# Kernel optimization log

Hardware: AMD Instinct MI355X
Metric: run time of the kernel (lower is better)

The kernel has to match this reference:

```python
"""Hybrid bidirectional encoder trunk (Hymba-style parallel head groups), 2 layers, applied to two request batches with shared weights.

Each layer: h = RMSNorm(x); z = h @ w_in, whose columns are split into
  [q (8x64) | k (2x64) | v (2x64) | attention gate (512) | fourier input (512) | fourier gate (512)].
Mixer A: bidirectional sliding-window GQA (|i-j| <= 128), per-head learned sink logit, QK RMS-norm, rotary (theta 1e4), computed over banded 128-blocks.
Mixer B: FNet-style Fourier mixing in 4 channel groups of 128: Re(2-D DFT over (positions, group channels)), then a per-group linear map.
Each branch output is multiplied by SiLU(its gate); branch outputs are concatenated (512 + 512 = 1024) and passed through one output projection; residual add.

Inputs:  x_prompt (BATCH, SEQ, D_MODEL), x_sample (DEC_BATCH, DEC_SEQ, D_MODEL), stacked per-layer weights.
Outputs: (y_prompt (BATCH, SEQ, D_MODEL), y_sample (DEC_BATCH, DEC_SEQ, D_MODEL)).
"""
import jax, jax.numpy as jnp
from jax import lax

D_MODEL = 1024
BATCH = 4
SEQ = 4096
DEPTH = 2
DEC_BATCH = 8
DEC_SEQ = 4096

HEAD_DIM = 64
N_Q_HEADS = 8
N_KV_HEADS = 2
Q_PER_KV = N_Q_HEADS // N_KV_HEADS
ATTN_WIDTH = N_Q_HEADS * HEAD_DIM
KV_WIDTH = N_KV_HEADS * HEAD_DIM
FOURIER_WIDTH = D_MODEL - ATTN_WIDTH
N_FOURIER_GROUPS = 4
FOURIER_GROUP_DIM = FOURIER_WIDTH // N_FOURIER_GROUPS
MIX_WIDTH = ATTN_WIDTH + FOURIER_WIDTH
IN_WIDTH = ATTN_WIDTH + 2 * KV_WIDTH + ATTN_WIDTH + FOURIER_WIDTH + FOURIER_WIDTH
IN_SPLITS = (ATTN_WIDTH,
             ATTN_WIDTH + KV_WIDTH,
             ATTN_WIDTH + 2 * KV_WIDTH,
             2 * ATTN_WIDTH + 2 * KV_WIDTH,
             2 * ATTN_WIDTH + 2 * KV_WIDTH + FOURIER_WIDTH)
WINDOW = 128
BLOCK = 128
ROPE_THETA = 10000.0
EPS = 1e-6
NEG = -1e30


def rms_norm(x, gain):
    xf = x.astype(jnp.float32)
    xf = xf * lax.rsqrt(jnp.mean(xf * xf, axis=-1, keepdims=True) + EPS)
    return (xf * gain.astype(jnp.float32)).astype(x.dtype)


def rope(t):
    S = t.shape[1]
    half = HEAD_DIM // 2
    inv_freq = 1.0 / (ROPE_THETA ** (jnp.arange(half, dtype=jnp.float32) / half))
    ang = jnp.arange(S, dtype=jnp.float32)[:, None] * inv_freq[None, :]
    cos = jnp.cos(ang)[None, :, None, :]
    sin = jnp.sin(ang)[None, :, None, :]
    t1, t2 = t[..., :half], t[..., half:]
    return jnp.concatenate([t1 * cos - t2 * sin, t2 * cos + t1 * sin], axis=-1)


def banded_sink_attention(q, k, v, sink):
    B, S = q.shape[0], q.shape[1]
    nb = S // BLOCK
    qb = q.reshape(B, nb, BLOCK, N_KV_HEADS, Q_PER_KV, HEAD_DIM)
    pad = ((0, 0), (BLOCK, BLOCK), (0, 0), (0, 0))

    def bands(t):
        tb = jnp.pad(t, pad).reshape(B, nb + 2, BLOCK, N_KV_HEADS, HEAD_DIM)
        return jnp.concatenate([tb[:, :-2], tb[:, 1:-1], tb[:, 2:]], axis=2)

    kb, vb = bands(k), bands(v)
    s = jnp.einsum('bnqkgd,bnmkd->bnkgqm', qb, kb) * (HEAD_DIM ** -0.5)
    qi = jnp.arange(BLOCK)[:, None]
    mi = jnp.arange(3 * BLOCK)[None, :]
    rel = mi - BLOCK - qi
    key_pos = jnp.arange(nb)[:, None, None] * BLOCK + mi[None] - BLOCK
    valid = (jnp.abs(rel) <= WINDOW)[None] & (key_pos >= 0) & (key_pos < S)
    s = jnp.where(valid[None, :, None, None], s, NEG)
    sink_l = sink.astype(jnp.float32).reshape(N_KV_HEADS, Q_PER_KV)[None, None, :, :, None, None]
    m = jnp.maximum(jnp.max(s, axis=-1, keepdims=True), sink_l)
    p = jnp.exp(s - m)
    denom = jnp.sum(p, axis=-1, keepdims=True) + jnp.exp(sink_l - m)
    o = jnp.einsum('bnkgqm,bnmkd->bnqkgd', p / denom, vb)
    return o.reshape(B, S, ATTN_WIDTH)


def fourier_mix(u, w_lin):
    B, S = u.shape[0], u.shape[1]
    ug = u.astype(jnp.float32).reshape(B, S, N_FOURIER_GROUPS, FOURIER_GROUP_DIM)
    f = jnp.real(jnp.fft.fft2(ug, axes=(1, 3), norm='ortho'))
    out = jnp.einsum('bsgc,gcd->bsgd', f, w_lin.astype(jnp.float32))
    return out.reshape(B, S, FOURIER_WIDTH)


def hybrid_layer(x, g_norm, w_in, q_gain, k_gain, sink, w_four, w_out):
    B, S, _ = x.shape
    h = rms_norm(x, g_norm)
    z = h @ w_in
    q, k, v, g_attn, u, g_four = jnp.split(z, IN_SPLITS, axis=-1)
    q = rms_norm(q.reshape(B, S, N_Q_HEADS, HEAD_DIM), q_gain).astype(jnp.float32)
    k = rms_norm(k.reshape(B, S, N_KV_HEADS, HEAD_DIM), k_gain).astype(jnp.float32)
    v = v.reshape(B, S, N_KV_HEADS, HEAD_DIM).astype(jnp.float32)
    attn = banded_sink_attention(rope(q), rope(k), v, sink).astype(x.dtype)
    four = fourier_mix(u, w_four).astype(x.dtype)
    mixed = jnp.concatenate([jax.nn.silu(g_attn) * attn, jax.nn.silu(g_four) * four], axis=-1)
    return x + mixed @ w_out


def setup_inputs(seed: int = 0) -> dict:
    key = jax.random.key(seed)
    ks = jax.random.split(key, 9)
    f32 = jnp.float32
    x_prompt = jax.random.normal(ks[0], (BATCH, SEQ, D_MODEL), f32)
    x_sample = jax.random.normal(ks[1], (DEC_BATCH, DEC_SEQ, D_MODEL), f32)
    norm_gain = 1.0 + 0.02 * jax.random.normal(ks[2], (DEPTH, D_MODEL), f32)
    w_in = jax.random.normal(ks[3], (DEPTH, D_MODEL, IN_WIDTH), f32) * D_MODEL ** -0.5
    q_norm_gain = 1.0 + 0.02 * jax.random.normal(ks[4], (DEPTH, HEAD_DIM), f32)
    k_norm_gain = 1.0 + 0.02 * jax.random.normal(ks[5], (DEPTH, HEAD_DIM), f32)
    sink_logit = 0.5 * jax.random.normal(ks[6], (DEPTH, N_Q_HEADS), f32)
    w_fourier = jax.random.normal(ks[7], (DEPTH, N_FOURIER_GROUPS, FOURIER_GROUP_DIM, FOURIER_GROUP_DIM), f32) * FOURIER_GROUP_DIM ** -0.5
    w_out = jax.random.normal(ks[8], (DEPTH, MIX_WIDTH, D_MODEL), f32) * MIX_WIDTH ** -0.5
    return {'x_prompt': x_prompt, 'x_sample': x_sample, 'norm_gain': norm_gain, 'w_in': w_in,
            'q_norm_gain': q_norm_gain, 'k_norm_gain': k_norm_gain, 'sink_logit': sink_logit,
            'w_fourier': w_fourier, 'w_out': w_out}


def reference(x_prompt, x_sample, norm_gain, w_in, q_norm_gain, k_norm_gain, sink_logit, w_fourier, w_out):
    y_prompt = x_prompt
    y_sample = x_sample
    for l in range(DEPTH):
        params = (norm_gain[l], w_in[l], q_norm_gain[l], k_norm_gain[l], sink_logit[l], w_fourier[l], w_out[l])
        y_prompt = hybrid_layer(y_prompt, *params)
        y_sample = hybrid_layer(y_sample, *params)
    return (y_prompt, y_sample)
```

## Files before the change

### kernel.hip

```cpp
#include <hip/hip_runtime.h>
#include <cstdio>
#include <cstdint>

#define LAS __attribute__((address_space(3)))
typedef _Float16 f16;
typedef _Float16 f16x8 __attribute__((ext_vector_type(8)));
typedef _Float16 f16x4 __attribute__((ext_vector_type(4)));
typedef _Float16 f16x2 __attribute__((ext_vector_type(2)));
typedef float f32x4 __attribute__((ext_vector_type(4)));
typedef float f32x2 __attribute__((ext_vector_type(2)));
typedef unsigned u32x4 __attribute__((ext_vector_type(4)));
typedef unsigned u32x2 __attribute__((ext_vector_type(2)));

constexpr int SEQ = 4096, NBATCH = 12, MROWS = NBATCH * SEQ  , DM = 1024, INW = 2304, N1 = 2816;
constexpr int ROWS_PROMPT = 4 * SEQ;
constexpr float EPS = 1e-6f;
constexpr float LOG2E = 1.4426950408889634f;
constexpr int NTHREADS = 512;
constexpr int LDS_RS = 152 * 1024 + 256;
constexpr int LDS_BYTES = LDS_RS + 9 * 256 * 2;
constexpr int LDS_MISC = 152 * 1024;
constexpr int LDS_TAB = 128 * 1024;

constexpr size_t SZ_XH = (size_t)MROWS * 1024 * 2, SZ_Q = (size_t)MROWS * 512 * 2, SZ_KV = (size_t)MROWS * 128 * 2;
// ... 251 lines not shown
            for (int n = 0; n < 2; ++n) {
                cs[n] = *(const f32x4*)(ropeC + pos0 * 32 + 8 * fq + 4 * n); sn[n] = *(const f32x4*)(ropeS + pos0 * 32 + 8 * fq + 4 * n);
                c16[n] = *(const f32x4*)(rot + 8 * fq + 4 * n); s16[n] = *(const f32x4*)(rot + 32 + 8 * fq + 4 * n);
            }
#pragma unroll
            for (int ai = 0; ai < 2; ++ai) {
                if (ai == 1) {
#pragma unroll
                    for (int k = 0; k < 5; ++k)
#pragma unroll
                        for (int n = 0; n < 2; ++n) { const f32x4 c2 = cs[n] * c16[n] - sn[n] * s16[n]; sn[n] = sn[n] * c16[n] + cs[n] * s16[n]; cs[n] = c2; }
                }
#pragma unroll
                for (int m = 0; m < 4; ++m) {
                    const int row = row0 + ai * 128 + m * 16;
                    const float rs = rsv[ai * 4 + m];
                    float v[2][8];
#pragma unroll
                    for (int bj = 0; bj < 2; ++bj)
#pragma unroll
                        for (int e = 0; e < 8; ++e) v[bj][e] = acc[ai][bj][m][e >> 2][e & 3] * rs;
                    float ss = 0.f;
#pragma unroll
                    for (int bj = 0; bj < 2; ++bj)
#pragma unroll
                        for (int e = 0; e < 8; ++e) ss += v[bj][e] * v[bj][e];
                    ss += __shfl_xor(ss, 16); ss += __shfl_xor(ss, 32);
                    const float rn = __builtin_amdgcn_rsqf(ss * (1.0f / 64.0f) + EPS);
                    float o0[8], o1[8];
#pragma unroll
                    for (int e = 0; e < 8; ++e) {
                        const float cc = cs[e >> 2][e & 3], sv = sn[e >> 2][e & 3];
                        const float q0 = v[0][e] * rn * gv[0][e >> 2][e & 3], q1 = v[1][e] * rn * gv[1][e >> 2][e & 3];
                        o0[e] = (q0 * cc - q1 * sv) * oscale; o1[e] = (q1 * cc + q0 * sv) * oscale;
                    }
                    f16* p = (pn <= 1) ? Q + (size_t)row * 512 + (pn * 4 + wc) * 64 + 8 * fq : K + (size_t)row * 128 + wc * 64 + 8 * fq;
                    *(u32x4*)p = pack8(o0); *(u32x4*)(p + 32) = pack8(o1);
                    if (m < 3) {
#pragma unroll
                        for (int n = 0; n < 2; ++n) { const f32x4 c2 = cs[n] * c16[n] - sn[n] * s16[n]; sn[n] = sn[n] * c16[n] + cs[n] * s16[n]; cs[n] = c2; }
                    }
                }
            }
        } else {
#pragma unroll
            for (int ai = 0; ai < 2; ++ai)
#pragma unroll
                for (int m = 0; m < 4; ++m) {
                    const int row = row0 + ai * 128 + m * 16;
                    const float rs = rsv[ai * 4 + m];
                    float v[2][8];
#pragma unroll
                    for (int bj = 0; bj < 2; ++bj)
#pragma unroll
                        for (int e = 0; e < 8; ++e) v[bj][e] = acc[ai][bj][m][e >> 2][e & 3] * rs;
                    if (pn == 2) {
                        f16* p = V + (size_t)row * 128 + (wc - 2) * 64 + 8 * fq; *(u32x4*)p = pack8(v[0]); *(u32x4*)(p + 32) = pack8(v[1]);
                    } else if (pn <= 4) {
#pragma unroll
                        for (int bj = 0; bj < 2; ++bj)
#pragma unroll
                            for (int e = 0; e < 8; ++e) v[bj][e] = silu_f(v[bj][e]);
                        f16* p = GA + (size_t)row * 512 + (pn - 3) * 256 + wc * 64 + 8 * fq;
                        *(u32x4*)p = pack8(v[0]); *(u32x4*)(p + 32) = pack8(v[1]);
                    } else if (pn <= 6) {
#pragma unroll
                        for (int bj = 0; bj < 2; ++bj)
#pragma unroll
                            for (int e = 0; e < 8; ++e) v[bj][e] = silu_f(v[bj][e]);
                        const int gq = 2 * (pn - 5) + (wc >> 1), cg8 = 8 * (wc & 1) + fq;
                        f16* p = GF + ((size_t)(((row >> 12) * 4 + gq) * 16 + cg8) * 4096 + (row & 4095)) * 8;
                        *(u32x4*)p = pack8(v[0]); *(u32x4*)(p + (size_t)4 * 4096 * 8) = pack8(v[1]);
                    } else {
                        const int cg8 = 8 * (wc & 1) + fq;
                        f16* p = Z + (((size_t)(((row >> 12) * 4 + (pn - 7)) * 16 + cg8) * 4096 + (row & 4095)) * 2 + (wc >> 1)) * 8;
                        *(u32x4*)p = pack8(v[0]); *(u32x4*)(p + (size_t)4 * 4096 * 16) = pack8(v[1]);
                    }
                }
        }
    }
};

struct Epi2 {
    const float* __restrict__ xp; const float* __restrict__ xs; float* __restrict__ out; f16* XH; float* __restrict__ SS; int layer;
    __device__ __forceinline__ void prepare(LAS unsigned char*, const pg8::StaticOrder&, int) const {}
    __device__ __forceinline__ void operator()(const f32x4 (&acc)[2][2][4][2], const pg8::Unit& u, int, LAS unsigned char*, int wr, int wc, int fr_, int fq_) const {
        int fr = fr_, fq = fq_; asm volatile("" : "+v"(fr), "+v"(fq));
        const int row0 = u.pm * 256 + wr * 64 + fr, col0 = u.pn * 256 + wc * 64 + 8 * fq;
        if (layer == 0) {
#pragma unroll
            for (int ai = 0; ai < 2; ++ai) {
                f16x8 xh[4][2];
#pragma unroll
                for (int m = 0; m < 4; ++m)
#pragma unroll
                    for (int bj = 0; bj < 2; ++bj) xh[m][bj] = *(const f16x8*)(XH + (size_t)(row0 + ai * 128 + m * 16) * DM + col0 + bj * 32);
#pragma unroll
                for (int m = 0; m < 4; ++m) {
                    const int row = row0 + ai * 128 + m * 16;
                    float ss = 0.f;
#pragma unroll
                    for (int bj = 0; bj < 2; ++bj) {
                        f16x8 hv;
#pragma unroll
                        for (int e = 0; e < 8; ++e) { hv[e] = (f16)((float)xh[m][bj][e] + acc[ai][bj][m][e >> 2][e & 3]); const float tr = (float)hv[e]; ss += tr * tr; }
                        *(f16x8*)(XH + (size_t)row * DM + col0 + bj * 32) = hv;
                    }
                    ss += __shfl_xor(ss, 16); ss += __shfl_xor(ss, 32);
                    if (fq == 0) SS[(size_t)row * 16 + u.pn * 4 + wc] = ss;
                }
            }
        } else {
            f16x8 xh[2][4][2];
#pragma unroll
            for (int ai = 0; ai < 2; ++ai)
#pragma unroll
                for (int m = 0; m < 4; ++m)
#pragma unroll
                    for (int bj = 0; bj < 2; ++bj) xh[ai][m][bj] = *(const f16x8*)(XH + (size_t)(row0 + ai * 128 + m * 16) * DM + col0 + bj * 32);
#pragma unroll
            for (int ai = 0; ai < 2; ++ai)
#pragma unroll
                for (int m = 0; m < 4; ++m) {
                    float* dst = out + (size_t)(row0 + ai * 128 + m * 16) * DM + col0;
#pragma unroll
                    for (int bj = 0; bj < 2; ++bj) {
                        f32x4 x0, x1;
#pragma unroll
                        for (int e = 0; e < 4; ++e) { x0[e] = (float)xh[ai][m][bj][e] + acc[ai][bj][m][0][e]; x1[e] = (float)xh[ai][m][bj][4 + e] + acc[ai][bj][m][1][e]; }
                        *(f32x4*)(dst + bj * 32) = x0; *(f32x4*)(dst + bj * 32 + 4) = x1;
                    }
                }
        }
    }
};

__device__ void p0_mmat(const Args& a, LAS unsigned char* lds) {
    LAS float* ct = (LAS float*)lds; LAS float* st = ct + 128;
    int tid_ = threadIdx.x; asm volatile("" : "+v"(tid_)); const int tid = tid_;
    if (tid < 128) { float s, c; sincospif((float)tid * (1.0f / 64.0f), &s, &c); ct[tid] = c; st[tid] = s; }
    __syncthreads();
    float* MM = (float*)(a.ws + WS_MM);
    const int total = 2 * 4 * 128 * 64;
    for (int idx = blockIdx.x * NTHREADS + tid; idx < total; idx += gridDim.x * NTHREADS) {
        const int d4 = idx & 63, cp = (idx >> 6) & 127, lg = idx >> 13;
        const float* W = a.w_four + (size_t)lg * 128 * 128 + 4 * (d4 & 31);
        const LAS float* tb = (d4 < 32) ? ct : st;
        f32x4 acc = {0.f, 0.f, 0.f, 0.f};
#pragma unroll 8
        for (int c = 0; c < 128; ++c) acc += *(const f32x4*)(W + c * 128) * tb[(cp * c) & 127];
        *(f32x4*)(MM + ((size_t)(lg * 128 + cp) * 256 + 4 * d4)) = acc * 0.08838834764831845f;
    }
    __syncthreads();
}
__device__ void p0_rope(const Args& a) {
    float* rc = (float*)(a.ws + WS_ROPE); float* rsn = rc + 4096 * 32;
    for (int idx = blockIdx.x * NTHREADS + threadIdx.x; idx < 4096 * 32; idx += gridDim.x * NTHREADS) {
        const int i = idx & 31, pos = idx >> 5;
        const float inv_freq = 1.0f / powf(10000.0f, (float)i * (1.0f / 32.0f));
        const float ang = (float)pos * inv_freq;
        float s, c; sincosf(ang, &s, &c);
        rc[idx] = c; rsn[idx] = s;
    }
    if (blockIdx.x == 0 && threadIdx.x < 64) {
        float* rot = (float*)(a.ws + WS_ROT);
        const int i = threadIdx.x & 31, step = (threadIdx.x < 32) ? 16 : 128;
        const float inv_freq = 1.0f / powf(10000.0f, (float)i * (1.0f / 32.0f));
        float s, c; sincosf((float)step * inv_freq, &s, &c);
        rot[(threadIdx.x < 32 ? 0 : 64) + i] = c; rot[(threadIdx.x < 32 ? 32 : 96) + i] = s;
    }
}
__device__ void p0_xconv(const Args& a) {
    f16* XH = (f16*)(a.ws + WS_XH); float* SS = (float*)(a.ws + WS_SS);
    int tid_ = threadIdx.x; asm volatile("" : "+v"(tid_));
    const int lane = tid_ & 63, wv = tid_ >> 6;
    const int nwv = (int)gridDim.x * 8;
    for (int row0 = (int)blockIdx.x * 8 + wv; row0 < MROWS; row0 += 4 * nwv) {
        f32x4 v[4][4];
#pragma unroll
        for (int r = 0; r < 4; ++r) {
            const int row = row0 + r * nwv;
            if (row < MROWS) {
                const float* src = (row < ROWS_PROMPT) ? a.x_prompt + (size_t)row * DM : a.x_sample + (size_t)(row - ROWS_PROMPT) * DM;
#pragma unroll
                for (int i = 0; i < 4; ++i) v[r][i] = __builtin_nontemporal_load((const f32x4*)(src + i * 256 + lane * 4));
            }
        }
#pragma unroll
        for (int r = 0; r < 4; ++r) {
            const int row = row0 + r * nwv;
            if (row < MROWS) {
                float ss = 0.f;
#pragma unroll
                for (int i = 0; i < 4; ++i) {
                    const f32x4 x = v[r][i];
                    ss += (x[0] * x[0] + x[1] * x[1]) + (x[2] * x[2] + x[3] * x[3]);
                    f16x4 h; h[0] = (f16)x[0]; h[1] = (f16)x[1]; h[2] = (f16)x[2]; h[3] = (f16)x[3];
                    *(f16x4*)(XH + (size_t)row * DM + i * 256 + lane * 4) = h;
                }
#pragma unroll
                for (int o = 1; o < 64; o <<= 1) ss += __shfl_xor(ss, o);
                if (lane < 16) SS[(size_t)row * 16 + lane] = (lane == 0) ? ss : 0.f;
            }
        }
    }
}
__device__ void p_weights_plain(const Args& a) {
    int tid_ = threadIdx.x; asm volatile("" : "+v"(tid_)); const int tid = tid_;
    const int cq = tid & 63, rq = tid >> 6;
    const int lc0 = 4 * cq;
    const int rho0 = 128 * ((lc0 >> 5) & 1) + 32 * (lc0 >> 6) + 16 * ((lc0 >> 2) & 1) + 4 * ((lc0 >> 3) & 3);
    f16* W1T = (f16*)(a.ws + WS_W1T); f16* W2T = (f16*)(a.ws + WS_W2T);
    for (int u = blockIdx.x; u < 704; u += gridDim.x) {
        const float* w; f16* dst; int ldw, col; f32x4 gn = {1.f, 1.f, 1.f, 1.f};
        if (u < 448) {
            const int l = u / 224, r = u % 224, pn = r >> 5, kblk = r & 31, k0 = kblk * 32 + 4 * rq;
            const int L = pn * 256 + lc0; col = (L < 1280) ? L : L + 512; ldw = INW;
            w = a.w_in + (size_t)l * DM * INW + (size_t)k0 * INW;
            gn = *(const f32x4*)(a.norm_gain + l * DM + k0);
            dst = W1T + ((size_t)l * N1 + pn * 256 + rho0) * 1024 + k0;
        } else {
            const int r = u - 448, l = r >> 7, pn = (r >> 5) & 3, kblk = r & 31, k0 = kblk * 32 + 4 * rq;
            col = pn * 256 + lc0; ldw = DM;
            w = a.w_out + (size_t)l * DM * DM + (size_t)k0 * DM;
            dst = W2T + ((size_t)l * DM + pn * 256 + rho0) * 1024 + k0;
        }
        f32x4 x[4];
#pragma unroll
        for (int i = 0; i < 4; ++i) x[i] = *(const f32x4*)(w + (size_t)i * ldw + col) * gn[i];
#pragma unroll
        for (int j = 0; j < 4; ++j) {
            f16x4 o;
#pragma unroll
            for (int i = 0; i < 4; ++i) o[i] = (f16)x[i][j];
            *(f16x4*)(dst + (size_t)j * 1024) = o;
        }
    }
}
__device__ void p_weights_prod(const Args& a, LAS unsigned char* lds) {
    int tid_ = threadIdx.x; asm volatile("" : "+v"(tid_)); const int tid = tid_;
    const int cq = tid & 63, rq = tid >> 6;
    const int lc0 = 4 * cq;
    const int rho0 = 128 * ((lc0 >> 5) & 1) + 32 * (lc0 >> 6) + 16 * ((lc0 >> 2) & 1) + 4 * ((lc0 >> 3) & 3);
    f16* W1T = (f16*)(a.ws + WS_W1T); const float* MM = (const float*)(a.ws + WS_MM);
    LAS float* wt = (LAS float*)lds;
    LAS float* mmt = (LAS float*)(lds + 16384);
    for (int u = blockIdx.x; u < 256; u += gridDim.x) {
        const int l = u >> 7, g = (u >> 5) & 3, kblk = u & 31, pn = 7 + g;
        __syncthreads();
        {
            const int rr = tid >> 4, c8 = (tid & 15) * 8;
            const float* src = a.w_in + (size_t)l * DM * INW + (size_t)(kblk * 32 + rr) * INW + 1280 + g * 128 + c8;
            const f32x4* msrc = (const f32x4*)(MM + (size_t)(l * 4 + g) * 128 * 256) + tid;
            f32x4 mreg[16];
#pragma unroll
            for (int j = 0; j < 16; ++j) mreg[j] = msrc[j * NTHREADS];
            *(LAS f32x4*)(wt + rr * 128 + c8) = *(const f32x4*)src; *(LAS f32x4*)(wt + rr * 128 + c8 + 4) = *(const f32x4*)(src + 4);
#pragma unroll
            for (int j = 0; j < 16; ++j) ((LAS f32x4*)mmt)[tid + j * NTHREADS] = mreg[j];
        }
        __syncthreads();
        f32x4 acc[4];
#pragma unroll
        for (int r2 = 0; r2 < 4; ++r2) acc[r2] = (f32x4){0.f, 0.f, 0.f, 0.f};
#pragma unroll 2
        for (int c0 = 0; c0 < 128; c0 += 4) {
            f32x4 w4[4], m4[4];
#pragma unroll
            for (int r2 = 0; r2 < 4; ++r2) w4[r2] = *(const LAS f32x4*)(wt + (4 * rq + r2) * 128 + c0);
#pragma unroll
            for (int cc = 0; cc < 4; ++cc) m4[cc] = *(const LAS f32x4*)(mmt + (c0 + cc) * 256 + lc0);
#pragma unroll
            for (int r2 = 0; r2 < 4; ++r2)
#pragma unroll
                for (int cc = 0; cc < 4; ++cc) acc[r2] += m4[cc] * w4[r2][cc];
        }
        const int k0 = kblk * 32 + 4 * rq;
        const f32x4 gn = *(const f32x4*)(a.norm_gain + l * DM + k0);
#pragma unroll
        for (int j = 0; j < 4; ++j) {
            f16x4 o;
#pragma unroll
            for (int r2 = 0; r2 < 4; ++r2) o[r2] = (f16)(acc[r2][j] * gn[r2]);
            *(f16x4*)(W1T + ((size_t)l * N1 + pn * 256 + rho0 + j) * 1024 + k0) = o;
        }
    }
    __syncthreads();
}

typedef float f32x16 __attribute__((ext_vector_type(16)));
typedef short s16x4 __attribute__((ext_vector_type(4)));
__device__ __forceinline__ f16x8 tr_pair(LAS unsigned char* p0, LAS unsigned char* p1) {
    const s16x4 lo = __builtin_amdgcn_ds_read_tr16_b64_v4i16((LAS s16x4*)p0);
    const s16x4 hi = __builtin_amdgcn_ds_read_tr16_b64_v4i16((LAS s16x4*)p1);
    return __builtin_bit_cast(f16x8, __builtin_shufflevector(lo, hi, 0, 1, 2, 3, 4, 5, 6, 7));
}
__device__ __forceinline__ float max3f(float a, float b, float c) { float d; asm("v_max3_f32 %0, %1, %2, %3" : "=v"(d) : "v"(a), "v"(b), "v"(c)); return d; }
__device__ __forceinline__ f16x8 pack_p(const f32x16& p, int s) {
    f16x8 r;
#pragma unroll
    for (int j = 0; j < 8; ++j) r[j] = (f16)p[8 * s + j];
    return r;
}
constexpr int GATE_STEP = 5;
__device__ void attn_phase(const Args& a, LAS unsigned char* lds, int layer) {
    int tid_ = threadIdx.x; asm volatile("" : "+v"(tid_)); const int tid = tid_;
    const int lane = tid & 63, wid = __builtin_amdgcn_readfirstlane(tid >> 6), r = lane & 31, h = lane >> 5;
    const int hq = wid >> 1, qh = wid & 1;
    const f16* Q = (const f16*)(a.ws + WS_Q); const f16* K = (const f16*)(a.ws + WS_K); const f16* V = (const f16*)(a.ws + WS_V);
    const f16* GA = (const f16*)(a.ws + WS_GA); f16* MIX = (f16*)(a.ws + WS_MIX);
    const int G = gridDim.x;
    int unit = blockIdx.x;
    if (unit >= 1536) return;
    float m0;
    {
        float gq = fabsf(a.qgain[layer * 64 + lane]), gk = fabsf(a.kgain[layer * 64 + lane]);
#pragma unroll
        for (int o = 1; o < 64; o <<= 1) { gq = fmaxf(gq, __shfl_xor(gq, o)); gk = fmaxf(gk, __shfl_xor(gk, o)); }
        m0 = __builtin_bit_cast(float, __builtin_amdgcn_readfirstlane(__builtin_bit_cast(int, 8.0f * gq * gk * LOG2E - 8.0f)));
    }
    u32x4 kreg[5], vreg[5];
#define ATT_LOAD(un) do { const int _qb = (un) & 63, _kvh = ((un) >> 6) & 1, _b = (un) >> 7, _q0 = _qb * 64; \
        _Pragma("unroll") for (int j = 0; j < 5; ++j) { const int i = tid + NTHREADS * j, rr = i >> 3, c = i & 7, kp0 = _q0 - 128 + rr, kp = kp0 < 0 ? 0 : (kp0 > SEQ - 1 ? SEQ - 1 : kp0); \
            const size_t off = ((size_t)(_b * SEQ + kp)) * 128 + _kvh * 64 + c * 8; kreg[j] = *(const u32x4*)(K + off); vreg[j] = *(const u32x4*)(V + off); } \
        } while (0)
    ATT_LOAD(unit);
    f16x8 qf[4];
#define ATT_QLOAD(un) do { const int _qp = ((un) & 63) * 64 + 32 * qh + r, _head = (((un) >> 6) & 1) * 4 + hq; const size_t _grow = (size_t)(((un) >> 7) * SEQ + _qp); \
        _Pragma("unroll") for (int s = 0; s < 4; ++s) qf[s] = *(const f16x8*)(Q + _grow * 512 + _head * 64 + 16 * s + 8 * h); } while (0)
    ATT_QLOAD(unit);
    const int blk = (lane >> 4) & 1, tq = (lane & 15) >> 2, tp = lane & 3;
#pragma unroll 1
    for (; unit < 1536; unit += G) {
        const int qb = unit & 63, kvh = (unit >> 6) & 1, b = unit >> 7, q0 = qb * 64;
        const int head = kvh * 4 + hq, qp = q0 + 32 * qh + r;
        const size_t grow = (size_t)(b * SEQ + qp);
        const float sinkv = a.sink[layer * 8 + head];
        __syncthreads();
#pragma unroll
        for (int j = 0; j < 5; ++j) {
            const int i = tid + NTHREADS * j, rr = i >> 3, c = i & 7;
            *(LAS u32x4*)(lds + rr * 128 + ((c ^ ((rr >> 1) & 7)) << 4)) = kreg[j];
            *(LAS u32x4*)(lds + 40960 + rr * 128 + (((c >> 1) ^ (rr & 3)) << 5) + ((c & 1) << 4)) = vreg[j];
        }
        __syncthreads();
        { const int un = (unit + G < 1536) ? unit + G : unit; ATT_LOAD(un); }
        f32x16 O0, O1;
#pragma unroll
        for (int i = 0; i < 16; ++i) { O0[i] = 0.f; O1[i] = 0.f; }
        float l = h ? 0.0f : __builtin_amdgcn_exp2f(sinkv * LOG2E - m0);
        const int lo_d = (-qp > -128) ? -qp : -128, hi_d = (SEQ - 1 - qp < 128) ? (SEQ - 1 - qp) : 128;
        const int ksw = (r >> 1) & 7;
        LAS unsigned char* kbase = lds + r * 128 + qh * 4096;
        LAS unsigned char* vbase = lds + 40960 + (4 * h + tq) * 128 + tp * 8 + qh * 4096;
        const int vsw0 = ((0 + blk) ^ tq) << 5, vsw1 = ((2 + blk) ^ tq) << 5;
        const int dbase = q0 - 128 + 32 * qh + 4 * h - qp;
        f16x8 kf[4];
#define ATT_KREAD(j_) do { _Pragma("unroll") for (int s = 0; s < 4; ++s) kf[s] = *(const LAS f16x8*)(kbase + (j_) * 4096 + (((2 * s + h) ^ ksw) << 4)); } while (0)
        f32x16 A;
#pragma unroll
        for (int i = 0; i < 16; ++i) A[i] = -m0;
        ATT_KREAD(0);
#pragma unroll
        for (int s = 0; s < 4; ++s) A = __builtin_amdgcn_mfma_f32_32x32x16_f16(kf[s], qf[s], A, 0, 0, 0);
        u32x4 gw[2][2];
        auto step = [&](const int j, auto mode_) __attribute__((always_inline)) {
            constexpr int MODE = decltype(mode_)::value;
            f32x16 S = A;
            if (MODE < 2) ATT_KREAD(j + 1);
            f16x8 vf[2][2];
#pragma unroll
            for (int sp = 0; sp < 2; ++sp) {
                LAS unsigned char* va = vbase + (32 * j + 16 * sp) * 128;
                vf[sp][0] = tr_pair(va + vsw0, va + 1024 + vsw0);
                vf[sp][1] = tr_pair(va + vsw1, va + 1024 + vsw1);
            }
            __builtin_amdgcn_sched_barrier(0);
            if (MODE < 2) {
#pragma unroll
                for (int i = 0; i < 16; ++i) A[i] = -m0;
#pragma unroll
                for (int s = 0; s < 4; ++s) A = __builtin_amdgcn_mfma_f32_32x32x16_f16(kf[s], qf[s], A, 0, 0, 0);
            }
            if (MODE == 0 && j == GATE_STEP) {
#pragma unroll
                for (int dt = 0; dt < 2; ++dt)
#pragma unroll
                    for (int kk = 0; kk < 2; ++kk) gw[dt][kk] = *(const u32x4*)(GA + grow * 512 + head * 64 + 32 * dt + 8 * (2 * kk + h));
            }
            if (MODE == 1) { const int un = (unit + G < 1536) ? unit + G : unit; ATT_QLOAD(un); }
            __builtin_amdgcn_sched_barrier(0);
            const int k0s = q0 - 128 + 32 * (qh + j);
            if (j == 0 || j == 8 || k0s < 0 || k0s + 32 > SEQ) {
                const int base = dbase + 32 * j;
#pragma unroll
                for (int i = 0; i < 16; ++i) { const int d0 = base + (i & 3) + 8 * (i >> 2); if (d0 < lo_d || d0 > hi_d) S[i] = -1e30f; }
            }

#pragma unroll
            for (int i = 0; i < 16; ++i) S[i] = __builtin_amdgcn_exp2f(S[i]);
            l += ((S[0] + S[1]) + (S[2] + S[3])) + ((S[4] + S[5]) + (S[6] + S[7])) + (((S[8] + S[9]) + (S[10] + S[11])) + ((S[12] + S[13]) + (S[14] + S[15])));
#pragma unroll
            for (int sp = 0; sp < 2; ++sp) {
                const f16x8 pf = pack_p(S, sp);
                O0 = __builtin_amdgcn_mfma_f32_32x32x16_f16(vf[sp][0], pf, O0, 0, 0, 0);
                O1 = __builtin_amdgcn_mfma_f32_32x32x16_f16(vf[sp][1], pf, O1, 0, 0, 0);
            }
        };
#pragma unroll 1
        for (int j = 0; j < 7; ++j) step(j, std::integral_constant<int, 0>{});
        step(7, std::integral_constant<int, 1>{});
        step(8, std::integral_constant<int, 2>{});
#undef ATT_KREAD
        const float inv = 1.0f / (l + __shfl_xor(l, 32));
#pragma unroll
        for (int dt = 0; dt < 2; ++dt)
#pragma unroll
            for (int kk = 0; kk < 2; ++kk) {
                u32x2 glo = {gw[dt][kk][0], gw[dt][kk][1]}, ghi = {gw[dt][kk][2], gw[dt][kk][3]};
#pragma unroll
                for (int w2 = 0; w2 < 2; ++w2) { const auto sw = __builtin_amdgcn_permlane32_swap(glo[w2], ghi[w2], false, false); glo[w2] = sw[0]; ghi[w2] = sw[1]; }
                const f16x4 g0 = __builtin_bit_cast(f16x4, glo), g1 = __builtin_bit_cast(f16x4, ghi);
                f16x4 o0, o1;
#pragma unroll
                for (int j = 0; j < 4; ++j) {
                    o0[j] = (f16)((dt ? O1[8 * kk + j] : O0[8 * kk + j]) * inv * (float)g0[j]);
                    o1[j] = (f16)((dt ? O1[8 * kk + 4 + j] : O0[8 * kk + 4 + j]) * inv * (float)g1[j]);
                }
                u32x2 a0 = __builtin_bit_cast(u32x2, o0), a1 = __builtin_bit_cast(u32x2, o1);
#pragma unroll
                for (int w2 = 0; w2 < 2; ++w2) { const auto sw = __builtin_amdgcn_permlane32_swap(a0[w2], a1[w2], false, false); a0[w2] = sw[0]; a1[w2] = sw[1]; }
                const u32x4 st = {a0[0], a0[1], a1[0], a1[1]};
                *(u32x4*)(MIX + grow * 1024 + head * 64 + 32 * dt + 8 * (2 * kk + h)) = st;
            }
    }
#undef ATT_LOAD
#undef ATT_QLOAD
}

__device__ void fft_tables(LAS unsigned char* lds) {
    LAS f16* CF = (LAS f16*)(lds + LDS_TAB); LAS f16* SF = CF + 4096; LAS f16* NSF = SF + 4096;
    for (int e = threadIdx.x; e < 4096; e += NTHREADS) {
        const int jj = e & 7, lane = (e >> 3) & 63, kt = (e >> 9) & 1, s = e >> 10, h = lane >> 5;
        const int n = 16 * s + 8 * (jj >> 2) + 4 * h + (jj & 3), k = 32 * kt + (lane & 31);
        float sn, cs; sincospif((float)((n * k) & 63) * (1.0f / 32.0f), &sn, &cs);
        CF[e] = (f16)(cs * 0.125f); SF[e] = (f16)(sn * 0.125f); NSF[e] = (f16)(-sn * 0.125f);
    }
}
__device__ void p0_twiddle(const Args& a) {
    f32x2* TW = (f32x2*)(a.ws + WS_TW);
    for (int idx = blockIdx.x * NTHREADS + threadIdx.x; idx < 4096; idx += gridDim.x * NTHREADS) {
        const int lane = idx & 63, reg = (idx >> 6) & 15, kt = (idx >> 10) & 1, mt = idx >> 11, h = lane >> 5;
        const int n2 = 32 * mt + (reg & 3) + 8 * (reg >> 2) + 4 * h, k1 = 32 * kt + (lane & 31);
        float sn, cs; sincospif((float)(n2 * k1) * (1.0f / 2048.0f), &sn, &cs);
        TW[((((mt * 2 + kt) * 8 + (reg >> 1)) * 64 + lane) << 1) + (reg & 1)] = (f32x2){cs, sn};
    }
}
__device__ void fft_phase(const Args& a, LAS unsigned char* lds) {
    int tid_ = threadIdx.x; asm volatile("" : "+v"(tid_)); const int tid = tid_;
    const int lane = tid & 63, wid = __builtin_amdgcn_readfirstlane(tid >> 6), r = lane & 31, h = lane >> 5;
    const f16* Z = (const f16*)(a.ws + WS_Z); const f16* GF = (const f16*)(a.ws + WS_GF);
    const f32x2* TW = (const f32x2*)(a.ws + WS_TW);
    f16* FOUR = (f16*)(a.ws + WS_FOUR);
    const int G = gridDim.x;
    int unit = blockIdx.x;
    if (unit >= 768) return;
    f16x8 pin[4][4];
#define FFT_LOAD(un) do { const size_t _b0 = (size_t)(((un) >> 6) * 4 + (((un) >> 4) & 3)) * 16 + ((un) & 15); \
        int _tl = tid; asm volatile("" : "+v"(_tl)); \
        _Pragma("unroll") for (int it = 0; it < 4; ++it) { const f16* zp = Z + (_b0 * 4096 + 2 * (_tl + NTHREADS * it)) * 16; \
            _Pragma("unroll") for (int q = 0; q < 4; ++q) pin[it][q] = *(const f16x8*)(zp + 8 * q); } } while (0)
    FFT_LOAD(unit);
#pragma unroll 1
    for (; unit < 768; unit += G) {
    const int cg8 = unit & 15, g = (unit >> 4) & 3, b = unit >> 6;
    const size_t blk0 = (size_t)((b * 4 + g) * 16 + cg8) * 4096;
    __syncthreads();
#pragma unroll
    for (int it = 0; it < 4; ++it) {
        const int token = 2 * (tid + NTHREADS * it);
        const int n1 = token >> 6, n2 = token & 63;
        const int off = n1 * 128 + (((n2 >> 4) ^ (n1 & 3)) << 5) + (n2 & 15) * 2;
#pragma unroll
        for (int ch = 0; ch < 8; ++ch) {
            *(LAS f16x2*)(lds + ch * 16384 + off) = (f16x2){pin[it][0][ch], pin[it][2][ch]};
            *(LAS f16x2*)(lds + ch * 16384 + 8192 + off) = (f16x2){pin[it][1][ch], pin[it][3][ch]};
        }
    }
    __syncthreads();
    LAS unsigned char* img = lds + wid * 16384;
    const LAS f16x8* CF = (const LAS f16x8*)(lds + LDS_TAB) + lane; const LAS f16x8* SF = CF + 512; const LAS f16x8* NSF = SF + 512;
    const int blk = (lane >> 4) & 1, tq = (lane & 15) >> 2, tp = lane & 3;
    f32x16 X[2][2];
#pragma unroll
    for (int i = 0; i < 2; ++i)
#pragma unroll
        for (int j = 0; j < 2; ++j)
#pragma unroll
            for (int e = 0; e < 16; ++e) X[i][j][e] = 0.f;
#pragma unroll
    for (int mt = 0; mt < 2; ++mt) {
        f32x16 Yr[2], Yi[2];
#pragma unroll
        for (int j = 0; j < 2; ++j)
#pragma unroll
            for (int e = 0; e < 16; ++e) { Yr[j][e] = 0.f; Yi[j][e] = 0.f; }
#pragma unroll
        for (int which = 0; which < 2; ++which)
#pragma unroll
            for (int s = 0; s < 4; ++s) {
                LAS unsigned char* pa = img + which * 8192 + (16 * s + 4 * h + tq) * 128 + (((2 * mt + blk) ^ tq) << 5) + tp * 8;
                const f16x8 af = tr_pair(pa, pa + 8 * 128);
#pragma unroll
                for (int kt = 0; kt < 2; ++kt) {
                    const f16x8 cf = CF[(s * 2 + kt) * 64], sf = which ? NSF[(s * 2 + kt) * 64] : SF[(s * 2 + kt) * 64];
                    if (which == 0) { Yr[kt] = __builtin_amdgcn_mfma_f32_32x32x16_f16(af, cf, Yr[kt], 0, 0, 0); Yi[kt] = __builtin_amdgcn_mfma_f32_32x32x16_f16(af, sf, Yi[kt], 0, 0, 0); }
                    else { Yr[kt] = __builtin_amdgcn_mfma_f32_32x32x16_f16(af, sf, Yr[kt], 0, 0, 0); Yi[kt] = __builtin_amdgcn_mfma_f32_32x32x16_f16(af, cf, Yi[kt], 0, 0, 0); }
                }
            }
        f16x8 trf[2][2], tif[2][2];
#pragma unroll
        for (int kt = 0; kt < 2; ++kt) {
            int lane_l = lane; asm volatile("" : "+v"(lane_l));
            const f32x4* tw = (const f32x4*)TW + ((mt * 2 + kt) * 8) * 64 + lane_l;
            f32x16 tr, ti;
#pragma unroll
            for (int p = 0; p < 8; ++p) { const f32x4 cs = tw[p * 64];
                tr[2 * p] = Yr[kt][2 * p] * cs[0] - Yi[kt][2 * p] * cs[1]; ti[2 * p] = Yr[kt][2 * p] * cs[1] + Yi[kt][2 * p] * cs[0];
                tr[2 * p + 1] = Yr[kt][2 * p + 1] * cs[2] - Yi[kt][2 * p + 1] * cs[3]; ti[2 * p + 1] = Yr[kt][2 * p + 1] * cs[3] + Yi[kt][2 * p + 1] * cs[2]; }
#pragma unroll
            for (int sp = 0; sp < 2; ++sp) { trf[kt][sp] = pack_p(tr, sp); tif[kt][sp] = pack_p(ti, sp); }
        }
#pragma unroll
        for (int sp = 0; sp < 2; ++sp)
#pragma unroll
            for (int mt2 = 0; mt2 < 2; ++mt2) {
                const f16x8 cf = CF[((2 * mt + sp) * 2 + mt2) * 64], nsf = NSF[((2 * mt + sp) * 2 + mt2) * 64];
#pragma unroll
                for (int kt = 0; kt < 2; ++kt) {
                    X[mt2][kt] = __builtin_amdgcn_mfma_f32_32x32x16_f16(cf, trf[kt][sp], X[mt2][kt], 0, 0, 0);
                    X[mt2][kt] = __builtin_amdgcn_mfma_f32_32x32x16_f16(nsf, tif[kt][sp], X[mt2][kt], 0, 0, 0);
                }
            }
    }
#pragma unroll
    for (int mt2 = 0; mt2 < 2; ++mt2)
#pragma unroll
        for (int kt = 0; kt < 2; ++kt)
#pragma unroll
            for (int e = 0; e < 16; ++e) {
                const int token = 32 * kt + r + 64 * (32 * mt2 + (e & 3) + 8 * (e >> 2) + 4 * h);
                *(LAS f16*)(img + token * 2) = (f16)X[mt2][kt][e];
            }
    f16x8 gt[4][2];
    int tl = tid; asm volatile("" : "+v"(tl));
#pragma unroll
    for (int it = 0; it < 4; ++it) { const f16* gp = GF + (blk0 + 2 * (tl + NTHREADS * it)) * 8; gt[it][0] = *(const f16x8*)gp; gt[it][1] = *(const f16x8*)(gp + 8); }
    { const int un = (unit + G < 768) ? unit + G : unit; FFT_LOAD(un); }
    __syncthreads();
#pragma unroll
    for (int it = 0; it < 4; ++it) {
        const int token = 2 * (tl + NTHREADS * it);
        f16x8 o0, o1;
#pragma unroll
        for (int ch = 0; ch < 8; ++ch) {
            const f16x2 v = *(const LAS f16x2*)(lds + ch * 16384 + token * 2);
            o0[ch] = (f16)((float)v[0] * (float)gt[it][0][ch]); o1[ch] = (f16)((float)v[1] * (float)gt[it][1][ch]);
        }
        *(f16x8*)(FOUR + (blk0 + token) * 8) = o0; *(f16x8*)(FOUR + (blk0 + token) * 8 + 8) = o1;
    }
    }
#undef FFT_LOAD
}

#define XB_TMO      128
#define XB_XCNT(j)  (256  + 64 * (j))
#define XB_XSUB(j)  (1280 + 64 * (j))
#define XB_XGEN(j)  (2304 + 64 * (j))
#define XB_TOP      3328
#define XB_TOPGEN   3392
#define XCD_BAR_WORDS 3456
#define XB_SPIN_CAP (1u << 18)
__device__ __forceinline__ unsigned xb_ld(unsigned* p)              { return __hip_atomic_load(p, __ATOMIC_RELAXED, __HIP_MEMORY_SCOPE_AGENT); }
__device__ __forceinline__ unsigned xb_add(unsigned* p, unsigned v) { return __hip_atomic_fetch_add(p, v, __ATOMIC_RELAXED, __HIP_MEMORY_SCOPE_AGENT); }
__device__ __forceinline__ unsigned xb_xcc_id() { return (unsigned)__builtin_amdgcn_s_getreg((3 << 11) | 20) & 0xFu; }
#define XB_SPIN(cond, bar) do { unsigned _sp = 0; while (cond) { __builtin_amdgcn_s_sleep(1); \
    if ((++_sp & 255u) == 0u) { if (xb_ld(&(bar)[XB_TMO])) break; if (_sp > XB_SPIN_CAP) { atomicAdd(&(bar)[XB_TMO], 1u); break; } } } } while (0)
struct XcdBarrier { unsigned* bar; unsigned x; volatile LAS unsigned* st; };
__device__ __forceinline__ XcdBarrier xcd_barrier_post(unsigned* bar, volatile LAS unsigned* st) {
    XcdBarrier b; b.bar = bar; b.x = xb_xcc_id(); b.st = st;
    if (threadIdx.x == 0) (void)xb_add(&bar[XB_XCNT(b.x)], 1u);
    return b;
}
__device__ __forceinline__ void xcd_barrier_complete(unsigned* bar, unsigned x, unsigned& nloc, unsigned& nx) {
    const unsigned G = gridDim.x * gridDim.y * gridDim.z;
    unsigned sum, cnt, mine, sp = 0u;
    for (;;) {
        sum = 0u; cnt = 0u; mine = 0u;
#pragma unroll 1
        for (unsigned j = 0; j < 16; ++j) { const unsigned c = xb_ld(&bar[XB_XCNT(j)]); sum += c; cnt += (c > 0u) ? 1u : 0u; mine = (j == x) ? c : mine; }
        if (sum == G) break;
        __builtin_amdgcn_s_sleep(1);
        if ((++sp & 255u) == 0u) { if (xb_ld(&bar[XB_TMO])) break; if (sp > XB_SPIN_CAP) { atomicAdd(&bar[XB_TMO], 1u); break; } }
    }
    nloc = mine > 0u ? mine : 1u; nx = cnt > 0u ? cnt : 1u;
}
__device__ __forceinline__ void xcd_barrier(const XcdBarrier& b) {
    asm volatile("s_waitcnt vmcnt(0)" ::: "memory");
    __syncthreads();
    if (threadIdx.x == 0) {
        unsigned* bar = b.bar; asm volatile("" : "+s"(bar));
        __builtin_amdgcn_s_waitcnt(0);
        unsigned nloc = b.st[0], nx = b.st[1];
        if (nloc == 0u) { xcd_barrier_complete(bar, b.x, nloc, nx); b.st[0] = nloc; b.st[1] = nx; }
        const unsigned old = xb_add(&bar[XB_XSUB(b.x)], 1u);
        const unsigned gen = old / nloc;
        if (old + 1u == (gen + 1u) * nloc) {
            __builtin_amdgcn_fence(__ATOMIC_RELEASE, "agent");
            asm volatile("s_waitcnt vmcnt(0)" ::: "memory");
            const unsigned og = xb_add(&bar[XB_TOP], 1u);
            const unsigned tg = og / nx;
            if (og + 1u == (tg + 1u) * nx) xb_add(&bar[XB_TOPGEN], 1u);
            else XB_SPIN(xb_ld(&bar[XB_TOPGEN]) == tg, bar);
            __builtin_amdgcn_fence(__ATOMIC_ACQUIRE, "agent");
            xb_add(&bar[XB_XGEN(b.x)], 1u);
            asm volatile("s_waitcnt vmcnt(0)" ::: "memory");
        } else {
            XB_SPIN(xb_ld(&bar[XB_XGEN(b.x)]) == gen, bar);
            __builtin_amdgcn_fence(__ATOMIC_ACQUIRE, "agent");
            asm volatile("s_waitcnt vmcnt(0)" ::: "memory");
        }
    }
    __syncthreads();
}

__global__ void __launch_bounds__(NTHREADS, 2) hymba_fwd(Args a) {
    extern __shared__ __attribute__((aligned(16))) unsigned char lds_raw[];
    LAS unsigned char* lds = (LAS unsigned char*)lds_raw;
    if (threadIdx.x < 2) ((volatile LAS unsigned*)(lds + LDS_MISC))[threadIdx.x] = 0u;
    __syncthreads();
    const XcdBarrier bar = xcd_barrier_post((unsigned*)(a.ws + WS_BAR), (volatile LAS unsigned*)(lds + LDS_MISC));
    const int lo = a.ph_lo, hi = a.ph_hi;
#define IN(k) (lo <= (k) && (k) < hi)
#define SEAM(k) do { if (IN(k) && IN((k) + 1)) xcd_barrier(bar); } while (0)
    if (IN(0)) { p0_mmat(a, lds); p0_rope(a); p0_twiddle(a); p_weights_plain(a); }
    SEAM(0);
    if (IN(1)) { p_weights_prod(a, lds); p0_xconv(a); }
    fft_tables(lds);
    SEAM(1);
#pragma unroll 1
    for (int layer = 0; layer < 2; ++layer) {
        const int pb = 2 + 3 * layer;
        if (IN(pb)) {
            pg8::Gemm g{(const f16*)(a.ws + WS_XH), (const f16*)(a.ws + WS_W1T) + (size_t)layer * N1 * 1024, MROWS, N1, 1024, nullptr};
            pg8::StaticOrder S; S.init(MROWS, N1, gridDim.x, blockIdx.x);
            const bool split = (gridDim.x == 256);
            if (split) S.hi = 2048;
            Epi1 E{a.ws, a.qgain + layer * 64, a.kgain + layer * 64};
            pg8::gemm_phase<Epi1, false>(lds, g, S, E);
            if (split) {
                unsigned* tailq = (unsigned*)(a.ws + WS_BAR) + 3584 + 64 * layer;
                volatile LAS unsigned* qslot = (volatile LAS unsigned*)(lds + LDS_MISC) + 8;
                for (;;) {
                    if (threadIdx.x == 0) *qslot = __hip_atomic_fetch_add(tailq, 1u, __ATOMIC_RELAXED, __HIP_MEMORY_SCOPE_AGENT);
                    __syncthreads();
                    const unsigned q = *qslot;
                    __syncthreads();
                    if (q >= 256u) break;
                    pg8::Unit tu; S.unit_of(2048 + (int)(q >> 2), tu);
                    gemm1_tail_quadrant(lds, g.A, g.Bt, a.ws, tu.pm, tu.pn, (int)((q >> 1) & 1u), (int)(q & 1u));
                }
            }
        }
        SEAM(pb);
        if (IN(pb + 1)) {
#pragma unroll 1
            for (int part = 0; part < 2; ++part) {
                if ((part ^ (int)((blockIdx.x >> 3) & 1)) == 0) attn_phase(a, lds, layer);
                else fft_phase(a, lds);
            }
        }
        SEAM(pb + 1);
        if (IN(pb + 2)) {
            pg8::Gemm g{(const f16*)(a.ws + WS_MIX), (const f16*)(a.ws + WS_W2T) + (size_t)layer * 1024 * 1024, MROWS, 1024, 1024, (const f16*)(a.ws + WS_FOUR)};
            pg8::StaticOrder S; S.init(MROWS, 1024, gridDim.x, blockIdx.x);
            Epi2 E{a.x_prompt, a.x_sample, a.out, (f16*)(a.ws + WS_XH), (float*)(a.ws + WS_SS), layer};
            pg8::gemm_phase<Epi2, true>(lds, g, S, E);
        }
        if (layer == 0) SEAM(pb + 2);
    }
#undef IN
#undef SEAM
}

extern "C" void kernel_launch(void* const* d_in, const int* in_sizes, int n_in, void* d_out, int out_size, void* d_ws, size_t ws_size, hipStream_t stream) {
    static int grid = 0;
    if (grid == 0) {
        int dev = 0, cus = 0, per_cu = 0;
        hipGetDevice(&dev);
        hipDeviceGetAttribute(&cus, hipDeviceAttributeMultiprocessorCount, dev);
        hipFuncSetAttribute((const void*)hymba_fwd, hipFuncAttributeMaxDynamicSharedMemorySize, LDS_BYTES);
        hipOccupancyMaxActiveBlocksPerMultiprocessor(&per_cu, (const void*)hymba_fwd, NTHREADS, LDS_BYTES);
        if (per_cu < 1) { fprintf(stderr, "kernel_launch: occupancy query says %d blocks/CU\n", per_cu); per_cu = 1; }
        if (per_cu > 1) per_cu = 1;
        grid = cus * per_cu;
        if (ws_size < WS_END) { fprintf(stderr, "kernel_launch: workspace too small (%zu < %zu)\n", ws_size, (size_t)WS_END); grid = -1; }
    }
    if (grid < 0) return;
    hipMemsetAsync((char*)d_ws + WS_BAR, 0, 16384, stream);
    Args a{};
    a.x_prompt = (const float*)d_in[0]; a.x_sample = (const float*)d_in[1]; a.norm_gain = (const float*)d_in[2]; a.w_in = (const float*)d_in[3];
    a.qgain = (const float*)d_in[4]; a.kgain = (const float*)d_in[5]; a.sink = (const float*)d_in[6]; a.w_four = (const float*)d_in[7]; a.w_out = (const float*)d_in[8];
    a.out = (float*)d_out; a.ws = (unsigned char*)d_ws; a.ph_lo = 0; a.ph_hi = 8;
// ... 5 lines not shown
```

Before: 1.071 ms.

## Reuse sliding K/V window across consecutive attention units via LDS ring buffer

Assigns each block a contiguous range of attention units instead of a grid-stride set, and keeps K/V rows in a 512-row swizzled LDS ring. Each unit fetches only the 64 new K/V rows and inserts them mid-loop, together with the gate load, instead of reloading the full 320-row window. This cuts global K/V traffic and LDS fill work, but makes load balance depend on contiguous chunking and adds full reloads at batch/head boundaries.

```diff
diff --git a/kernel.hip b/kernel.hip
--- a/kernel.hip
+++ b/kernel.hip
@@ -577,15 +577,16 @@
     for (int j = 0; j < 8; ++j) r[j] = (f16)p[8 * s + j];
     return r;
 }
-constexpr int GATE_STEP = 5;
+constexpr int FILL_STEP = 4, ATT_V = 65536;
 __device__ void attn_phase(const Args& a, LAS unsigned char* lds, int layer) {
     int tid_ = threadIdx.x; asm volatile("" : "+v"(tid_)); const int tid = tid_;
     const int lane = tid & 63, wid = __builtin_amdgcn_readfirstlane(tid >> 6), r = lane & 31, h = lane >> 5;
     const int hq = wid >> 1, qh = wid & 1;
     const f16* Q = (const f16*)(a.ws + WS_Q); const f16* K = (const f16*)(a.ws + WS_K); const f16* V = (const f16*)(a.ws + WS_V);
     const f16* GA = (const f16*)(a.ws + WS_GA); f16* MIX = (f16*)(a.ws + WS_MIX);
-    const int G = gridDim.x;
-    int unit = blockIdx.x;
+    const int per = (1536 + (int)gridDim.x - 1) / (int)gridDim.x;
+    const int u_lo = blockIdx.x * per, u_hi = (u_lo + per < 1536) ? u_lo + per : 1536;
+    int unit = u_lo;
     if (unit >= 1536) return;
     float m0;
     {
@@ -599,39 +600,46 @@
         _Pragma("unroll") for (int j = 0; j < 5; ++j) { const int i = tid + NTHREADS * j, rr = i >> 3, c = i & 7, kp0 = _q0 - 128 + rr, kp = kp0 < 0 ? 0 : (kp0 > SEQ - 1 ? SEQ - 1 : kp0); \
             const size_t off = ((size_t)(_b * SEQ + kp)) * 128 + _kvh * 64 + c * 8; kreg[j] = *(const u32x4*)(K + off); vreg[j] = *(const u32x4*)(V + off); } \
         } while (0)
-    ATT_LOAD(unit);
+    u32x4 kn, vn;
     f16x8 qf[4];
 #define ATT_QLOAD(un) do { const int _qp = ((un) & 63) * 64 + 32 * qh + r, _head = (((un) >> 6) & 1) * 4 + hq; const size_t _grow = (size_t)(((un) >> 7) * SEQ + _qp); \
         _Pragma("unroll") for (int s = 0; s < 4; ++s) qf[s] = *(const f16x8*)(Q + _grow * 512 + _head * 64 + 16 * s + 8 * h); } while (0)
     ATT_QLOAD(unit);
     const int blk = (lane >> 4) & 1, tq = (lane & 15) >> 2, tp = lane & 3;
 #pragma unroll 1
-    for (; unit < 1536; unit += G) {
+    for (; unit < u_hi; ++unit) {
         const int qb = unit & 63, kvh = (unit >> 6) & 1, b = unit >> 7, q0 = qb * 64;
         const int head = kvh * 4 + hq, qp = q0 + 32 * qh + r;
         const size_t grow = (size_t)(b * SEQ + qp);
         const float sinkv = a.sink[layer * 8 + head];
+        if (unit == u_lo || qb == 0) {
+            ATT_LOAD(unit);
+            __syncthreads();
+#pragma unroll
+            for (int j = 0; j < 5; ++j) {
+                const int i = tid + NTHREADS * j, c = i & 7, rr = (q0 - 128 + (i >> 3)) & 511;
+                *(LAS u32x4*)(lds + rr * 128 + ((c ^ ((rr >> 1) & 7)) << 4)) = kreg[j];
+                *(LAS u32x4*)(lds + ATT_V + rr * 128 + (((c >> 1) ^ (rr & 3)) << 5) + ((c & 1) << 4)) = vreg[j];
+            }
+        }
         __syncthreads();
-#pragma unroll
-        for (int j = 0; j < 5; ++j) {
-            const int i = tid + NTHREADS * j, rr = i >> 3, c = i & 7;
-            *(LAS u32x4*)(lds + rr * 128 + ((c ^ ((rr >> 1) & 7)) << 4)) = kreg[j];
-            *(LAS u32x4*)(lds + 40960 + rr * 128 + (((c >> 1) ^ (rr & 3)) << 5) + ((c & 1) << 4)) = vreg[j];
-        }
-        __syncthreads();
-        { const int un = (unit + G < 1536) ? unit + G : unit; ATT_LOAD(un); }
+        {
+            const int kp0 = q0 + 192 + (tid >> 3), kp = kp0 > SEQ - 1 ? SEQ - 1 : kp0;
+            const size_t off = ((size_t)(b * SEQ + kp)) * 128 + kvh * 64 + (tid & 7) * 8; kn = *(const u32x4*)(K + off); vn = *(const u32x4*)(V + off);
+        }
         f32x16 O0, O1;
 #pragma unroll
         for (int i = 0; i < 16; ++i) { O0[i] = 0.f; O1[i] = 0.f; }
         float l = h ? 0.0f : __builtin_amdgcn_exp2f(sinkv * LOG2E - m0);
         const int lo_d = (-qp > -128) ? -qp : -128, hi_d = (SEQ - 1 - qp < 128) ? (SEQ - 1 - qp) : 128;
         const int ksw = (r >> 1) & 7;
-        LAS unsigned char* kbase = lds + r * 128 + qh * 4096;
-        LAS unsigned char* vbase = lds + 40960 + (4 * h + tq) * 128 + tp * 8 + qh * 4096;
+        LAS unsigned char* kbase = lds + r * 128;
+        LAS unsigned char* vbase = lds + ATT_V + (4 * h + tq) * 128 + tp * 8;
+        const int k0w = q0 - 128 + 32 * qh;
         const int vsw0 = ((0 + blk) ^ tq) << 5, vsw1 = ((2 + blk) ^ tq) << 5;
         const int dbase = q0 - 128 + 32 * qh + 4 * h - qp;
         f16x8 kf[4];
-#define ATT_KREAD(j_) do { _Pragma("unroll") for (int s = 0; s < 4; ++s) kf[s] = *(const LAS f16x8*)(kbase + (j_) * 4096 + (((2 * s + h) ^ ksw) << 4)); } while (0)
+#define ATT_KREAD(j_) do { const int _ro = ((k0w + 32 * (j_)) & 511) << 7; _Pragma("unroll") for (int s = 0; s < 4; ++s) kf[s] = *(const LAS f16x8*)(kbase + _ro + (((2 * s + h) ^ ksw) << 4)); } while (0)
         f32x16 A;
 #pragma unroll
         for (int i = 0; i < 16; ++i) A[i] = -m0;
@@ -646,7 +654,7 @@
             f16x8 vf[2][2];
 #pragma unroll
             for (int sp = 0; sp < 2; ++sp) {
-                LAS unsigned char* va = vbase + (32 * j + 16 * sp) * 128;
+                LAS unsigned char* va = vbase + (((k0w + 32 * j) & 511) << 7) + 16 * sp * 128;
                 vf[sp][0] = tr_pair(va + vsw0, va + 1024 + vsw0);
                 vf[sp][1] = tr_pair(va + vsw1, va + 1024 + vsw1);
             }
@@ -657,13 +665,7 @@
 #pragma unroll
                 for (int s = 0; s < 4; ++s) A = __builtin_amdgcn_mfma_f32_32x32x16_f16(kf[s], qf[s], A, 0, 0, 0);
             }
-            if (MODE == 0 && j == GATE_STEP) {
-#pragma unroll
-                for (int dt = 0; dt < 2; ++dt)
-#pragma unroll
-                    for (int kk = 0; kk < 2; ++kk) gw[dt][kk] = *(const u32x4*)(GA + grow * 512 + head * 64 + 32 * dt + 8 * (2 * kk + h));
-            }
-            if (MODE == 1) { const int un = (unit + G < 1536) ? unit + G : unit; ATT_QLOAD(un); }
+            if (MODE == 1) { const int un = (unit + 1 < u_hi) ? unit + 1 : unit; ATT_QLOAD(un); }
             __builtin_amdgcn_sched_barrier(0);
             const int k0s = q0 - 128 + 32 * (qh + j);
             if (j == 0 || j == 8 || k0s < 0 || k0s + 32 > SEQ) {
@@ -683,7 +685,18 @@
             }
         };
 #pragma unroll 1
-        for (int j = 0; j < 7; ++j) step(j, std::integral_constant<int, 0>{});
+        for (int j = 0; j < FILL_STEP; ++j) step(j, std::integral_constant<int, 0>{});
+        {
+            const int c = tid & 7, rr = (q0 + 192 + (tid >> 3)) & 511;
+            *(LAS u32x4*)(lds + rr * 128 + ((c ^ ((rr >> 1) & 7)) << 4)) = kn;
+            *(LAS u32x4*)(lds + ATT_V + rr * 128 + (((c >> 1) ^ (rr & 3)) << 5) + ((c & 1) << 4)) = vn;
+#pragma unroll
+            for (int dt = 0; dt < 2; ++dt)
+#pragma unroll
+                for (int kk = 0; kk < 2; ++kk) gw[dt][kk] = *(const u32x4*)(GA + grow * 512 + head * 64 + 32 * dt + 8 * (2 * kk + h));
+        }
+#pragma unroll 1
+        for (int j = FILL_STEP; j < 7; ++j) step(j, std::integral_constant<int, 0>{});
         step(7, std::integral_constant<int, 1>{});
         step(8, std::integral_constant<int, 2>{});
 #undef ATT_KREAD
```

Measured after the change: 1.054 ms. About the same (-1.6%).
